# Kernel optimization log

Hardware: AMD Instinct MI355X
Metric: run time of the kernel (lower is better)

Reference implementation:

```python
import math
import jax, jax.numpy as jnp
from jax import lax

D_MODEL = 1024
BATCH = 8
SEQ = 2048
DEPTH = 4

CHUNK = 64
Q_BLOCK = 128
N_MEM = 256
EPS = 1e-6
F32 = jnp.float32

GLA_HEADS = 4
GLA_DK = 32
GLA_DV = 64
GLA_GATE_RANK = 16
GLA_GATE_TAU = 16.0
GLA_QK = GLA_HEADS * GLA_DK
GLA_V = GLA_HEADS * GLA_DV
S5_GROUPS = 16
S5_GROUP_CH = 16
S5_STATE = 64
S5_WIDTH = S5_GROUPS * S5_GROUP_CH
S5_DT_MIN = 1e-3
S5_DT_MAX = 1e-1
FOX_HEADS = 8
FOX_DH = 64
FOX_W = FOX_HEADS * FOX_DH
XA_HEADS = 4
XA_DH = D_MODEL // XA_HEADS
D_FF = 2816
N_BRANCH = 3
IN_SIZES = (GLA_QK, GLA_QK, GLA_V, GLA_V, GLA_GATE_RANK, S5_WIDTH, FOX_W, FOX_W, FOX_W, FOX_HEADS, N_BRANCH * D_MODEL)
D_IN = GLA_QK + GLA_QK + GLA_V + GLA_V + GLA_GATE_RANK + S5_WIDTH + 3 * FOX_W + FOX_HEADS + N_BRANCH * D_MODEL


def rms_norm(x, g):
    xf = x.astype(F32)
    y = xf * lax.rsqrt(jnp.mean(xf * xf, axis=-1, keepdims=True) + EPS)
    return (y * g.astype(F32)).astype(x.dtype)


def swiglu(h, w_gu, w_down):
    gate, up = jnp.split(h @ w_gu, 2, axis=-1)
    return (jax.nn.silu(gate) * up) @ w_down


def split_cols(p, sizes):
    outs, off = [], 0
    for s in sizes:
        outs.append(p[..., off:off + s])
        off += s
    return outs


def gla_chunked(q, k, v, log_a):
    b, l, h, dk = q.shape
    dv = v.shape[-1]
    n = l // CHUNK

    def to_chunks(t):
        return t.astype(F32).reshape(b, n, CHUNK, h, t.shape[-1]).transpose(0, 3, 1, 2, 4)

    qc = to_chunks(q) * (dk ** -0.5)
    kc = to_chunks(k)
    vc = to_chunks(v)
    g = jnp.cumsum(to_chunks(log_a), axis=3)
    g_last = g[:, :, :, -1:, :]
    eg, ieg = jnp.exp(g), jnp.exp(-g)
    q_fwd = qc * eg
    a_fwd = jnp.einsum('bhnid,bhnjd->bhnij', q_fwd, kc * ieg)
    a_bwd = jnp.einsum('bhnid,bhnjd->bhnij', qc * ieg, kc * eg)
    lower = jnp.tril(jnp.ones((CHUNK, CHUNK), dtype=bool))
    attn = jnp.where(lower, a_fwd, a_bwd)
    o_intra = jnp.einsum('bhnij,bhnje->bhnie', attn, vc)
    ds = jnp.einsum('bhncd,bhnce->nbhde', kc * jnp.exp(g_last - g), vc)
    decay = jnp.exp(g_last[:, :, :, 0, :]).transpose(2, 0, 1, 3)

    def step(s, inp):
        d, dsn = inp
        return d[..., None] * s + dsn, s

    _, s_prev = lax.scan(step, jnp.zeros((b, h, dk, dv), F32), (decay, ds))
    o_inter = jnp.einsum('bhncd,nbhde->bhnce', q_fwd, s_prev)
    o = (o_intra + o_inter).transpose(0, 2, 3, 1, 4).reshape(b, l, h, dv)
    return o.astype(v.dtype)


def s5_ssm(u, a_re, a_im, log_dt, b_re, b_im, c_re, c_im, d_skip):
    bsz, l, _ = u.shape
    uf = u.astype(F32).reshape(bsz, l, S5_GROUPS, S5_GROUP_CH)
    lam_re = jnp.minimum(a_re.astype(F32), -1e-4)
    lam_im = a_im.astype(F32)
    dt = jnp.exp(log_dt.astype(F32))[:, None]
    mag = jnp.exp(lam_re * dt)
    ab_re = mag * jnp.cos(lam_im * dt)
    ab_im = mag * jnp.sin(lam_im * dt)
    den = lam_re * lam_re + lam_im * lam_im
    z_re = ((ab_re - 1.0) * lam_re + ab_im * lam_im) / den
    z_im = (ab_im * lam_re - (ab_re - 1.0) * lam_im) / den
    br, bi = b_re.astype(F32), b_im.astype(F32)
    bb_re = z_re[..., None] * br - z_im[..., None] * bi
    bb_im = z_re[..., None] * bi + z_im[..., None] * br
    bu_re = jnp.einsum('gph,blgh->blgp', bb_re, uf)
    bu_im = jnp.einsum('gph,blgh->blgp', bb_im, uf)

    def combine(e1, e2):
        a1r, a1i, b1r, b1i = e1
        a2r, a2i, b2r, b2i = e2
        return (a2r * a1r - a2i * a1i, a2r * a1i + a2i * a1r,
                a2r * b1r - a2i * b1i + b2r, a2r * b1i + a2i * b1r + b2i)

    shp = bu_re.shape
    _, _, x_re, x_im = lax.associative_scan(
        combine, (jnp.broadcast_to(ab_re, shp), jnp.broadcast_to(ab_im, shp), bu_re, bu_im), axis=1)
    y = (jnp.einsum('ghp,blgp->blgh', c_re.astype(F32), x_re)
         - jnp.einsum('ghp,blgp->blgh', c_im.astype(F32), x_im))
    y = y + d_skip.astype(F32).reshape(S5_GROUPS, S5_GROUP_CH) * uf
    return y.reshape(bsz, l, S5_WIDTH).astype(u.dtype)


def forgetting_attention(q, k, v, log_f):
    b, l, h, dh = q.shape
    fcum = jnp.cumsum(log_f, axis=1).transpose(0, 2, 1)
    qh, kh, vh = (t.transpose(0, 2, 1, 3) for t in (q, k, v))
    scale = dh ** -0.5
    neg = jnp.finfo(F32).min
    outs = []
    for i in range(l // Q_BLOCK):
        s0, s1 = i * Q_BLOCK, (i + 1) * Q_BLOCK
        logits = (jnp.einsum('bhqd,bhkd->bhqk', qh[:, :, s0:s1], kh[:, :, :s1]).astype(F32) * scale
                  + fcum[:, :, s0:s1, None] - fcum[:, :, None, :s1])
        mask = (s0 + jnp.arange(Q_BLOCK))[:, None] >= jnp.arange(s1)[None, :]
        p = jax.nn.softmax(jnp.where(mask, logits, neg), axis=-1)
        outs.append(jnp.einsum('bhqk,bhkd->bhqd', p.astype(vh.dtype), vh[:, :, :s1]))
    o = jnp.concatenate(outs, axis=2)
    return o.transpose(0, 2, 1, 3).reshape(b, l, h * dh)


def hybrid_mixer(h, w_in, gla_gate_w, gla_gate_b, gla_norm_g, w_gla_up,
                 s5_a_re, s5_a_im, s5_log_dt, s5_b_re, s5_b_im, s5_c_re, s5_c_im, s5_d,
                 s5_glu_w, s5_glu_b, w_s5_up, fox_f_b, w_fox_up, w_mix_out):
    b, l, _ = h.shape
    (gq, gk, gv, gr, gdown, su, fq, fk, fv, ff, gates) = split_cols(h @ w_in, IN_SIZES)
    log_a = jax.nn.log_sigmoid((gdown @ gla_gate_w + gla_gate_b).astype(F32)) / GLA_GATE_TAU
    o = gla_chunked(gq.reshape(b, l, GLA_HEADS, GLA_DK), gk.reshape(b, l, GLA_HEADS, GLA_DK),
                    gv.reshape(b, l, GLA_HEADS, GLA_DV), log_a.reshape(b, l, GLA_HEADS, GLA_DK))
    o = rms_norm(o, gla_norm_g.reshape(GLA_HEADS, GLA_DV)).reshape(b, l, GLA_V)
    gla_out = (o * jax.nn.silu(gr)) @ w_gla_up
    y = jax.nn.gelu(s5_ssm(su, s5_a_re, s5_a_im, s5_log_dt, s5_b_re, s5_b_im, s5_c_re, s5_c_im, s5_d))
    s5_out = (y * jax.nn.sigmoid(y @ s5_glu_w + s5_glu_b)) @ w_s5_up
    log_f = jax.nn.log_sigmoid(ff.astype(F32) + fox_f_b.astype(F32))
    fo = forgetting_attention(fq.reshape(b, l, FOX_HEADS, FOX_DH), fk.reshape(b, l, FOX_HEADS, FOX_DH),
                              fv.reshape(b, l, FOX_HEADS, FOX_DH), log_f)
    fox_out = fo @ w_fox_up
    g = jax.nn.sigmoid(gates.reshape(b, l, N_BRANCH, D_MODEL))
    mix = g[:, :, 0] * gla_out + g[:, :, 1] * s5_out + g[:, :, 2] * fox_out
    return mix @ w_mix_out


def memory_cross_attention(h, mem_n, w_q, w_kv, w_o):
    b, l, _ = h.shape
    m = mem_n.shape[1]
    q = (h @ w_q).reshape(b, l, XA_HEADS, XA_DH)
    k, v = jnp.split(mem_n @ w_kv, 2, axis=-1)
    k = k.reshape(b, m, XA_HEADS, XA_DH)
    v = v.reshape(b, m, XA_HEADS, XA_DH)
    logits = jnp.einsum('blhd,bmhd->bhlm', q, k).astype(F32) * (XA_DH ** -0.5)
    p = jax.nn.softmax(logits, axis=-1)
    o = jnp.einsum('bhlm,bmhd->blhd', p.astype(v.dtype), v).reshape(b, l, D_MODEL)
    return o @ w_o


def _normal(key, shape, scale):
    return jax.random.normal(key, shape, F32) * scale


def _gain(key, shape):
    return 1.0 + 0.02 * jax.random.normal(key, shape, F32)


def setup_inputs(seed: int = 0) -> dict:
    key = jax.random.key(seed)
    ks = list(jax.random.split(key, 48))
    L, D, P, G, HC = DEPTH, D_MODEL, S5_STATE, S5_GROUPS, S5_GROUP_CH
    inp = {}
    inp['x'] = _normal(ks[0], (BATCH, SEQ, D), 1.0)
    inp['mem'] = _normal(ks[1], (BATCH, N_MEM, D), 1.0)
    inp['ffn1_pre_g'] = _gain(ks[2], (L, D))
    inp['ffn1_w_gu'] = _normal(ks[3], (L, D, 2 * D_FF), D ** -0.5)
    inp['ffn1_w_down'] = _normal(ks[4], (L, D_FF, D), D_FF ** -0.5)
    inp['ffn1_post_g'] = _gain(ks[5], (L, D))
    inp['mix_pre_g'] = _gain(ks[6], (L, D))
    inp['w_in'] = _normal(ks[7], (L, D, D_IN), D ** -0.5)
    inp['gla_gate_w'] = _normal(ks[8], (L, GLA_GATE_RANK, GLA_QK), GLA_GATE_RANK ** -0.5)
    inp['gla_gate_b'] = _normal(ks[9], (L, GLA_QK), 0.1)
    inp['gla_norm_g'] = _gain(ks[10], (L, GLA_V))
    inp['w_gla_up'] = _normal(ks[11], (L, GLA_V, D), GLA_V ** -0.5)
    inp['s5_a_re'] = -0.5 + _normal(ks[12], (L, G, P), 0.01)
    inp['s5_a_im'] = jnp.pi * jnp.arange(P, dtype=F32) + _normal(ks[13], (L, G, P), 0.01)
    inp['s5_log_dt'] = jax.random.uniform(ks[14], (L, G), F32, math.log(S5_DT_MIN), math.log(S5_DT_MAX))
    inp['s5_b_re'] = _normal(ks[15], (L, G, P, HC), (HC ** -0.5) * math.sqrt(0.5))
    inp['s5_b_im'] = _normal(ks[16], (L, G, P, HC), (HC ** -0.5) * math.sqrt(0.5))
    inp['s5_c_re'] = _normal(ks[17], (L, G, HC, P), (P ** -0.5) * math.sqrt(0.5))
    inp['s5_c_im'] = _normal(ks[18], (L, G, HC, P), (P ** -0.5) * math.sqrt(0.5))
    inp['s5_d'] = _normal(ks[19], (L, S5_WIDTH), 1.0)
    inp['s5_glu_w'] = _normal(ks[20], (L, S5_WIDTH, S5_WIDTH), S5_WIDTH ** -0.5)
    inp['s5_glu_b'] = _normal(ks[21], (L, S5_WIDTH), 0.01)
    inp['w_s5_up'] = _normal(ks[22], (L, S5_WIDTH, D), S5_WIDTH ** -0.5)
    inp['fox_f_b'] = 2.0 + _normal(ks[23], (L, FOX_HEADS), 0.1)
    inp['w_fox_up'] = _normal(ks[24], (L, FOX_W, D), FOX_W ** -0.5)
    inp['w_mix_out'] = _normal(ks[25], (L, D, D), D ** -0.5)
    inp['mix_post_g'] = _gain(ks[26], (L, D))
    inp['xa_pre_g'] = _gain(ks[27], (L, D))
    inp['xa_mem_g'] = _gain(ks[28], (L, D))
    inp['xa_w_q'] = _normal(ks[29], (L, D, D), D ** -0.5)
    inp['xa_w_kv'] = _normal(ks[30], (L, D, 2 * D), D ** -0.5)
    inp['xa_w_o'] = _normal(ks[31], (L, D, D), D ** -0.5)
    inp['xa_post_g'] = _gain(ks[32], (L, D))
    inp['ffn2_pre_g'] = _gain(ks[33], (L, D))
    inp['ffn2_w_gu'] = _normal(ks[34], (L, D, 2 * D_FF), D ** -0.5)
    inp['ffn2_w_down'] = _normal(ks[35], (L, D_FF, D), D_FF ** -0.5)
    inp['ffn2_post_g'] = _gain(ks[36], (L, D))
    return inp


def reference(x, mem, ffn1_pre_g, ffn1_w_gu, ffn1_w_down, ffn1_post_g,
              mix_pre_g, w_in, gla_gate_w, gla_gate_b, gla_norm_g, w_gla_up,
              s5_a_re, s5_a_im, s5_log_dt, s5_b_re, s5_b_im, s5_c_re, s5_c_im, s5_d,
              s5_glu_w, s5_glu_b, w_s5_up, fox_f_b, w_fox_up, w_mix_out, mix_post_g,
              xa_pre_g, xa_mem_g, xa_w_q, xa_w_kv, xa_w_o, xa_post_g,
              ffn2_pre_g, ffn2_w_gu, ffn2_w_down, ffn2_post_g):
    for l in range(DEPTH):
        h = rms_norm(x, ffn1_pre_g[l])
        x = x + 0.5 * rms_norm(swiglu(h, ffn1_w_gu[l], ffn1_w_down[l]), ffn1_post_g[l])
        h = rms_norm(x, mix_pre_g[l])
# ... rest of the reference not shown
```

## Files before the change

kernel.hip:

```cpp
#include <hip/hip_runtime.h>
#include <hip/hip_cooperative_groups.h>
#include <cstdio>
#include <cstdint>
namespace cg = cooperative_groups;
namespace pg8 {
#define PG8_LAS __attribute__((address_space(3)))
typedef unsigned short bf16_t;
typedef short bf16x8 __attribute__((ext_vector_type(8)));
typedef float f32x4 __attribute__((ext_vector_type(4)));
typedef unsigned u32x4 __attribute__((ext_vector_type(4)));
constexpr int BM = 256, BK = 64, HALF = 128, HTB = HALF * BK * 2  , STAGE_BYTES = 8 * HTB, NXCD = 8, WGM = 8;

__host__ __device__ __forceinline__ int lds_byte(int r, int c) { const int st = (r >> 4) * 2 + (c >> 5), rr = r & 15, cc = c & 31, ob = rr * 64 + cc * 2; return st * 1024 + (ob ^ (((ob >> 9) & 1) << 5)); }
__host__ __device__ __forceinline__ void stage_rc(int b, int& R, int& C) { const int st = b / 1024, sb = b % 1024, swz = sb ^ (((sb >> 9) & 1) << 5); R = (st >> 1) * 16 + swz / 64; C = (st & 1) * 32 + (swz % 64) / 2; }
__host__ __device__ __forceinline__ int perm32(int rho) { const int n = rho >> 4, i = rho & 15; return 8 * (i >> 2) + 4 * n + (i & 3); }

struct Unit { int pm, pn; };
struct Gemm { const bf16_t* A; const bf16_t* Bt; int M, N, K; };

struct StaticOrder {
    int nM, nN, nwg, G, c;
    __host__ __device__ void init(int M, int N, int G_, int c_) { nM = M / BM; nN = N / BM; nwg = nM * nN; G = G_; c = c_; }
    __host__ __device__ bool next(int i, Unit& u) const {
        const long L = (long)i * G + c; if (L >= nwg) return false;
// ... 170 lines not shown
            PG8_WAIT_V(6); PG8_BAR; PG8_MMA(1, 1, At, B1); PG8_BAR;
            }
        }
        if constexpr (ALIGN_EPI) { if (wr == 0) PG8_BAR; }
        if constexpr (!Epi::AFTER_DRAIN) { int l2_; asm volatile("v_mbcnt_lo_u32_b32 %0, -1, 0\n\tv_mbcnt_hi_u32_b32 %0, -1, %0" : "=v"(l2_)); E(acc, cur, wr, wc, l2_ & 15, l2_ >> 4); S.done(cur); }
        if (!has_next) break;
#pragma unroll
        for (int a = 0; a < 2; ++a)
#pragma unroll
            for (int b = 0; b < 2; ++b)
#pragma unroll
                for (int m = 0; m < 4; ++m)
#pragma unroll
                    for (int n = 0; n < 2; ++n) acc[a][b][m][n] = (f32x4){0.f, 0.f, 0.f, 0.f};
        cur = nxt; cA = nA; cB = nB; ++ui;
        if constexpr (ALIGN_EPI) { if (wr == 1) PG8_BAR; }
    }
    PG8_WAIT_V(0);
    if constexpr (!ALIGN_EPI) { if (wr == 0) PG8_BAR; }
    PG8_BAR;
    if constexpr (Epi::AFTER_DRAIN) { E.fused(acc, cur, wr, wc, fr, fq, lds, wid, lane); S.done(cur); }
#undef PG8_SA
#undef PG8_SB
#undef PG8_STAGE
#undef PG8_LDA
#undef PG8_LDB
#undef PG8_MMA
#undef PG8_WAIT_V
#undef PG8_WAIT_L
#undef PG8_BAR
#undef PG8_SCHED
}
}
#ifndef REP_S5A
#define REP_S5A 1
#endif
#ifndef REP_GLAA
#define REP_GLAA 1
#endif
#ifndef REP_FOX
#define REP_FOX 1
#endif
#ifndef REP_S5C
#define REP_S5C 1
#endif
#ifndef REP_GLAC
#define REP_GLAC 1
#endif
#ifndef REP_MIXA
#define REP_MIXA 1
#endif
#ifndef REP_MIXC
#define REP_MIXC 1
#endif
#ifndef REP_XA
#define REP_XA 1
#endif
#ifndef REP_CONV
#define REP_CONV 1
#endif
#ifndef REP_ROW
#define REP_ROW 0
#endif
#ifndef EN_S5A
#define EN_S5A 1
#endif
// ... 39 lines not shown
static_assert(WS_P + (size_t)MTOK * LDP * 2 <= WS_H, "P fits");
constexpr size_t S5P_ABAR = 0, S5P_A64 = 8192, S5P_BBAR = 16384, S5P_CMAT = 16384 + 131072;

struct Params { const float* in[37]; float* out; unsigned char* ws; };

__device__ __forceinline__ unsigned f2bf(float f) { unsigned u = __builtin_bit_cast(unsigned, f); return (u + 0x7fffu + ((u >> 16) & 1u)) >> 16; }
__device__ __forceinline__ unsigned pk2(float lo, float hi) { return f2bf(lo) | (f2bf(hi) << 16); }
__device__ __forceinline__ float bf2f(unsigned h) { return __uint_as_float(h << 16); }
__device__ __forceinline__ float bflo(unsigned w) { return __uint_as_float(w << 16); }
__device__ __forceinline__ float bfhi(unsigned w) { return __uint_as_float(w & 0xffff0000u); }
#define LDS_WAIT() asm volatile("s_waitcnt lgkmcnt(0)" ::: "memory")
__device__ __forceinline__ float wave_sum(float v) {
#pragma unroll
    for (int o = 1; o < 64; o <<= 1) v += __shfl_xor(v, o);
    return v;
}
__device__ __forceinline__ float logsig(float z) { return fminf(z, 0.f) - logf(1.0f + expf(-fabsf(z))); }
__device__ __forceinline__ float sigmoidf_(float x) { return 1.0f / (1.0f + __expf(-x)); }
__device__ __forceinline__ float gelu_tanh(float x) { const float z = 0.7978845608028654f * (x + 0.044715f * x * x * x); const float t = 1.0f - 2.0f / (__expf(2.0f * z) + 1.0f); return 0.5f * x * (1.0f + t); }

__device__ __forceinline__ int srccol(int kind, int j) {
    if (kind == 0) return j;
    if (kind == 1) { const int pn = j >> 8, r = j & 255; return r < 128 ? 128 * pn + r : 2816 + 128 * pn + (r - 128); }
    if (j < 768) return j;
    if (j < 1024) return 784 + (j - 768);
    if (j < 2560) return 1040 + (j - 1024);
    if (j < 2576) return 768 + (j - 2560);
    if (j < 2584) return 2576 + (j - 2576);
    if (j < 2816) return -1;
    return 2584 + (j - 2816);
}
__device__ __forceinline__ void transpose_item(const float* W, int K, int Nsrc, int Ndst, int kind, bf16* WT, float* scr, int item, int lane) {
    const int nblk = Ndst / 32, kb = item / nblk, nb = item % nblk, k0 = 64 * kb, n0 = 32 * nb;
    const int sc = srccol(kind, n0 + (lane & 31));
#pragma unroll 8
    for (int i = 0; i < 32; ++i) { const int kk = 2 * i + (lane >> 5); scr[kk * 33 + (lane & 31)] = sc >= 0 ? W[(size_t)(k0 + kk) * Nsrc + sc] : 0.f; }
    LDS_WAIT();
    const int c = lane & 7;
#pragma unroll
    for (int j = 0; j < 4; ++j) { const int n = (lane >> 3) + 8 * j; const float* s = scr + (8 * c) * 33 + n;
        v4u o; o.x = pk2(s[0 * 33], s[1 * 33]); o.y = pk2(s[2 * 33], s[3 * 33]); o.z = pk2(s[4 * 33], s[5 * 33]); o.w = pk2(s[6 * 33], s[7 * 33]);
        *(v4u*)(WT + (size_t)(n0 + n) * K + k0 + 8 * c) = o; }
    LDS_WAIT();
}
struct ConvJob { int in_idx; int K, Nsrc, Ndst, kind; size_t wo; };
__device__ __forceinline__ void convert_weights(unsigned char* ws, const float* const* tab, int l, char* lds, int gw, int NGW, int wave, int lane) {
    float* scr = (float*)(lds + wave * 8448);
    bf16* Wb = (bf16*)(ws + WS_W);
    const int  jin[13]  = {3, 4, 7, 11, 22, 24, 20, 25, 29, 30, 31, 34, 35};
    const int  jK[13]   = {1024, 2816, 1024, 256, 256, 512, 256, 1024, 1024, 1024, 1024, 1024, 2816};
    const int  jNs[13]  = {5632, 1024, D_IN, 1024, 1024, 1024, 256, 1024, 1024, 2048, 1024, 5632, 1024};
    const int  jNd[13]  = {5632, 1024, 5888, 1024, 1024, 1024, 256, 1024, 1024, 2048, 1024, 5632, 1024};
    const int  jkind[13]= {1, 0, 2, 0, 0, 0, 0, 0, 0, 0, 0, 1, 0};
    const size_t jwo[13]= {WO_GU1, WO_DOWN1, WO_IN, WO_GLAUP, WO_S5UP, WO_FOXUP, WO_GLU, WO_MIXOUT, WO_Q, WO_KV, WO_O, WO_GU2, WO_DOWN2};
    int base = 0;
#pragma unroll
    for (int j = 0; j < 13; ++j) {
        const int K = jK[j], Ns = jNs[j], Nd = jNd[j];
        const int nitems = (K / 64) * (Nd / 32);
        const float* W = tab[jin[j]] + (size_t)l * K * Ns;
        int first = (gw - (base % NGW) + NGW) % NGW;
        for (int it = first; it < nitems; it += NGW) transpose_item(W, K, Ns, Nd, jkind[j], Wb + jwo[j], scr, it, lane);
        base += nitems;
    }
}
__device__ __forceinline__ void s5_prep(unsigned char* ws, const float* const* tab, int l, int gtid, int GT) {
    unsigned char* sp = ws + WS_S5P;
    float2* ABAR = (float2*)(sp + S5P_ABAR); float2* A64 = (float2*)(sp + S5P_A64); float2* BBAR = (float2*)(sp + S5P_BBAR); bf16* CMAT = (bf16*)(sp + S5P_CMAT);
    const float* a_re = tab[12] + l * 1024; const float* a_im = tab[13] + l * 1024; const float* log_dt = tab[14] + l * 16;
// ... 22 lines not shown
    }
}
template <bool HASY, bool HASX, bool HASH>
__device__ __forceinline__ void rowop(const float* xin, float* xout, const bf16* Y, const float* postg, float coef, const float* preg, bf16* H, int nrows, int gw, int NGW, int lane) {
    for (int m = gw; m < nrows; m += NGW) {
        const f32x4* xr = (const f32x4*)(xin + (size_t)m * DM) + lane;
        f32x4 v[4];
#pragma unroll
        for (int j = 0; j < 4; ++j) v[j] = xr[64 * j];
        if (HASY) {
            const v2u* yr = (const v2u*)(Y + (size_t)m * DM) + lane; f32x4 y[4]; float s = 0.f;
#pragma unroll
            for (int j = 0; j < 4; ++j) { const v2u w = yr[64 * j]; y[j] = (f32x4){bflo(w.x), bfhi(w.x), bflo(w.y), bfhi(w.y)}; s += (y[j].x * y[j].x + y[j].y * y[j].y) + (y[j].z * y[j].z + y[j].w * y[j].w); }
            const float r = coef / sqrtf(wave_sum(s) * (1.0f / DM) + EPS);
#pragma unroll
            for (int j = 0; j < 4; ++j) { const f32x4 g = ((const f32x4*)postg)[lane + 64 * j]; v[j] += y[j] * g * r; }
        }
        if (HASX) { f32x4* xo = (f32x4*)(xout + (size_t)m * DM) + lane;
#pragma unroll
            for (int j = 0; j < 4; ++j) xo[64 * j] = v[j]; }
        if (HASH) {
            float s2 = 0.f;
#pragma unroll
            for (int j = 0; j < 4; ++j) s2 += (v[j].x * v[j].x + v[j].y * v[j].y) + (v[j].z * v[j].z + v[j].w * v[j].w);
            const float r2 = 1.0f / sqrtf(wave_sum(s2) * (1.0f / DM) + EPS);
            v2u* ho = (v2u*)(H + (size_t)m * DM) + lane;
#pragma unroll
            for (int j = 0; j < 4; ++j) { const f32x4 g = ((const f32x4*)preg)[lane + 64 * j]; v2u w; w.x = pk2(v[j].x * r2 * g.x, v[j].y * r2 * g.y); w.y = pk2(v[j].z * r2 * g.z, v[j].w * r2 * g.w); ho[64 * j] = w; }
        }
    }
}
template <int DH, bool FOX>
__device__ __forceinline__ void attn_unit(char* lds, const bf16* Qp, int ldq, const bf16* Kp, int ldk, const bf16* Vp, int ldv, bf16* Op, int ldo,
                                          int qpos0, int nkt, const float* Fc, float scale, int tid) {
    constexpr int KS = DH + 8, VS = 72, NPASS = DH / 64, CPR = DH / 8;
    bf16* Ks = (bf16*)lds; bf16* Vt = Ks + 64 * KS;
    const int lane = tid & 63, wave = tid >> 6, li = lane & 15, qd = lane >> 4;
    bf16x8 qf[DH / 32];
    { const bf16* qrow = Qp + (size_t)(wave * 16 + li) * ldq;
#pragma unroll
      for (int ks = 0; ks < DH / 32; ++ks) qf[ks] = *(const bf16x8*)(qrow + 32 * ks + 8 * qd); }
    const int qpos = qpos0 + wave * 16 + li;
    float Fq = 0.f; if (FOX) Fq = Fc[qpos];
    f32x4 oacc[DH / 16];
#pragma unroll
    for (int i = 0; i < DH / 16; ++i) oacc[i] = (f32x4){0.f, 0.f, 0.f, 0.f};
    float mrun = -INFINITY, lsum = 0.f;
    v4u kreg[NPASS], vreg[NPASS];
#pragma unroll
    for (int ps = 0; ps < NPASS; ++ps) { const int c = tid + NTHR * ps, key = c / CPR, dc = c % CPR;
        kreg[ps] = *(const v4u*)(Kp + (size_t)key * ldk + dc * 8); vreg[ps] = *(const v4u*)(Vp + (size_t)key * ldv + dc * 8); }
    for (int kt = 0; kt < nkt; ++kt) {
        __syncthreads();
#pragma unroll
        for (int ps = 0; ps < NPASS; ++ps) { const int c = tid + NTHR * ps, key = c / CPR, dc = c % CPR;
            *(v4u*)(Ks + key * KS + dc * 8) = kreg[ps];
            const v4u vv = vreg[ps];
            bf16* vt = Vt + (dc * 8) * VS + key;
            vt[0 * VS] = (bf16)(vv.x & 0xffffu); vt[1 * VS] = (bf16)(vv.x >> 16); vt[2 * VS] = (bf16)(vv.y & 0xffffu); vt[3 * VS] = (bf16)(vv.y >> 16);
            vt[4 * VS] = (bf16)(vv.z & 0xffffu); vt[5 * VS] = (bf16)(vv.z >> 16); vt[6 * VS] = (bf16)(vv.w & 0xffffu); vt[7 * VS] = (bf16)(vv.w >> 16); }
        __syncthreads();
        if (kt + 1 < nkt) {
#pragma unroll
            for (int ps = 0; ps < NPASS; ++ps) { const int c = tid + NTHR * ps, key = (kt + 1) * 64 + c / CPR, dc = c % CPR;
                kreg[ps] = *(const v4u*)(Kp + (size_t)key * ldk + dc * 8); vreg[ps] = *(const v4u*)(Vp + (size_t)key * ldv + dc * 8); }
        }
        f32x4 s[4];
#pragma unroll
        for (int kb = 0; kb < 4; ++kb) { s[kb] = (f32x4){0.f, 0.f, 0.f, 0.f};
#pragma unroll
            for (int ks = 0; ks < DH / 32; ++ks) { const bf16x8 a = *(const bf16x8*)(Ks + (16 * kb + li) * KS + 32 * ks + 8 * qd); s[kb] = __builtin_amdgcn_mfma_f32_16x16x32_bf16(a, qf[ks], s[kb], 0, 0, 0); } }
        float tmax = -INFINITY;
#pragma unroll
        for (int kb = 0; kb < 4; ++kb)
#pragma unroll
            for (int i = 0; i < 4; ++i) { const int key = kt * 64 + 16 * kb + 4 * qd + i; float v = s[kb][i] * scale;
                if (FOX) { v += Fq - Fc[key]; if (key > qpos) v = -INFINITY; }
                s[kb][i] = v; tmax = fmaxf(tmax, v); }
        tmax = fmaxf(tmax, __shfl_xor(tmax, 16)); tmax = fmaxf(tmax, __shfl_xor(tmax, 32));
        const float mnew = fmaxf(mrun, tmax);
        const float alpha = __expf(mrun - mnew);
        mrun = mnew;
        float psum = 0.f;
#pragma unroll
        for (int kb = 0; kb < 4; ++kb)
#pragma unroll
            for (int i = 0; i < 4; ++i) { const float e = __expf(s[kb][i] - mnew); s[kb][i] = e; psum += e; }
        lsum = lsum * alpha + psum;
#pragma unroll
        for (int i = 0; i < DH / 16; ++i) oacc[i] *= alpha;
        bf16x8 pf[2];
#pragma unroll
        for (int kk = 0; kk < 2; ++kk) { v4u w; w.x = pk2(s[2 * kk][0], s[2 * kk][1]); w.y = pk2(s[2 * kk][2], s[2 * kk][3]); w.z = pk2(s[2 * kk + 1][0], s[2 * kk + 1][1]); w.w = pk2(s[2 * kk + 1][2], s[2 * kk + 1][3]);
            pf[kk] = __builtin_bit_cast(bf16x8, w); }
#pragma unroll
        for (int db = 0; db < DH / 16; ++db)
#pragma unroll
            for (int kk = 0; kk < 2; ++kk) { const bf16* vp = Vt + (16 * db + li) * VS + 32 * kk + 4 * qd;
                const v2u lo = *(const v2u*)vp, hi = *(const v2u*)(vp + 16);
                v4u w; w.x = lo.x; w.y = lo.y; w.z = hi.x; w.w = hi.y;
                oacc[db] = __builtin_amdgcn_mfma_f32_16x16x32_bf16(__builtin_bit_cast(bf16x8, w), pf[kk], oacc[db], 0, 0, 0); }
    }
    lsum += __shfl_xor(lsum, 16); lsum += __shfl_xor(lsum, 32);
    const float inv = 1.0f / lsum;
    bf16* orow = Op + (size_t)(wave * 16 + li) * ldo + 4 * qd;
#pragma unroll
    for (int db = 0; db < DH / 16; ++db) { v2u w; w.x = pk2(oacc[db][0] * inv, oacc[db][1] * inv); w.y = pk2(oacc[db][2] * inv, oacc[db][3] * inv); *(v2u*)(orow + 16 * db) = w; }
}
__device__ __forceinline__ void fox_cumsum(const bf16* P, int b, int h, float fb, float* Fc, float* red, int tid) {
    const int lane = tid & 63, wave = tid >> 6;
    float lf[4];
#pragma unroll
    for (int i = 0; i < 4; ++i) { const float z = bf2f(P[(size_t)(b * SEQ + 4 * tid + i) * LDP + PC_FF + h]) + fb; lf[i] = logsig(z); }
    const float loc = (lf[0] + lf[1]) + (lf[2] + lf[3]);
    float inc = loc;
#pragma unroll
    for (int o = 1; o < 64; o <<= 1) { const float t = __shfl_up(inc, o); if (lane >= o) inc += t; }
    __syncthreads();
    if (lane == 63) red[wave] = inc;
    __syncthreads();
    float off = inc - loc;
    for (int w = 0; w < wave; ++w) off += red[w];
    float run = off;
#pragma unroll
    for (int i = 0; i < 4; ++i) { run += lf[i]; Fc[4 * tid + i] = run; }
    __syncthreads();
}
__device__ __forceinline__ void s5_load_u(const bf16* P, int row0, int g, float* us, int lane) {
    const v4u* src = (const v4u*)(P + (size_t)(row0 + lane) * LDP + PC_SU + g * 16);
    const v4u a = src[0], c = src[1];
    f32x4* dst = (f32x4*)(us + lane * 16);
    dst[0] = (f32x4){bflo(a.x), bfhi(a.x), bflo(a.y), bfhi(a.y)}; dst[1] = (f32x4){bflo(a.z), bfhi(a.z), bflo(a.w), bfhi(a.w)};
    dst[2] = (f32x4){bflo(c.x), bfhi(c.x), bflo(c.y), bfhi(c.y)}; dst[3] = (f32x4){bflo(c.z), bfhi(c.z), bflo(c.w), bfhi(c.w)};
    LDS_WAIT();
}
__device__ __forceinline__ void s5_bu(const float* us, int t, const float (&bre)[16], const float (&bim)[16], float& bur, float& bui) {
    const f32x4* up = (const f32x4*)(us + t * 16);
    bur = 0.f; bui = 0.f;
#pragma unroll
    for (int q = 0; q < 4; ++q) { const f32x4 u4 = up[q];
#pragma unroll
        for (int j = 0; j < 4; ++j) { bur += bre[4 * q + j] * u4[j]; bui += bim[4 * q + j] * u4[j]; } }
}
__device__ __forceinline__ void s5_passA(unsigned char* ws, const float* const* tab, char* lds, int gw, int NGW, int wave, int lane) {
    const bf16* P = (const bf16*)(ws + WS_P);
    const float2* ABAR = (const float2*)(ws + WS_S5P + S5P_ABAR); const float2* BBAR = (const float2*)(ws + WS_S5P + S5P_BBAR);
    float* L = (float*)(ws + WS_S5L);
    float* us = (float*)(lds + wave * 4096);
    for (int u = gw; u < 4096; u += NGW) {
        const int n = u & 31, g = (u >> 5) & 15, b = u >> 9;
        LDS_WAIT();
        s5_load_u(P, b * SEQ + n * 64, g, us, lane);
        float bre[16], bim[16];
#pragma unroll
        for (int h = 0; h < 16; ++h) { const float2 v = BBAR[(g * 64 + lane) * 16 + h]; bre[h] = v.x; bim[h] = v.y; }
        const float2 ab = ABAR[g * 64 + lane];
        float xr = 0.f, xi = 0.f;
        for (int t = 0; t < 64; ++t) { float bur, bui; s5_bu(us, t, bre, bim, bur, bui);
// ... 286 lines not shown
#define Wb ((bf16*)(ws + WS_W))
#define P ((bf16*)(ws + WS_P))
#define ACT ((bf16*)(ws + WS_P))
#define H ((bf16*)(ws + WS_H))
#define Y ((float*)(ws + WS_Y))
#define YB ((bf16*)(ws + WS_Y))
#define BRG ((bf16*)(ws + WS_BRG))
#define BRS ((bf16*)(ws + WS_BRS))
#define BRF ((bf16*)(ws + WS_BRF))
#define MIXB ((bf16*)(ws + WS_MIXB))
#define Qb ((bf16*)(ws + WS_Q))
#define XO ((bf16*)(ws + WS_XO))
#define KV ((bf16*)(ws + WS_KV))
#define MEMN ((bf16*)(ws + WS_MEMN))
#define X ((float*)tab[37])

#define GEMM(EpiT, epi, Ap, Bp, Mv, Nv, Kv) do { pg8::Gemm g_{(const pg8::bf16_t*)(Ap), (const pg8::bf16_t*)(Bp), (Mv), (Nv), (Kv)}; int bid_ = bid; const int G_ = G; asm volatile("" : "+s"(bid_)); pg8::StaticOrder S_; S_.init((Mv), (Nv), G_, bid_); \
        TIDS(); pg8::gemm_phase<EpiT, pg8::StaticOrder, true, true>(ldsg, g_, S_, epi, tid); __syncthreads(); } while (0)

    { PTRS(); TIDS();
#if EN_CONV
      convert_weights(ws, tab, 0, lds, gw, NGW, wave, lane);
      s5_prep(ws, tab, 0, bid * NTHR + tid, G * NTHR);
#if REP_CONV > 1
      convert_weights(ws, tab, 0, lds, gw, NGW, wave, lane);
#endif
#endif
      rowop<false, false, true>(tab[1], nullptr, nullptr, nullptr, 0.f, tab[28], MEMN, MMEM, gw, NGW, lane);
      rowop<false, true, true>(tab[0], X, nullptr, nullptr, 0.f, tab[2], H, MTOK, gw, NGW, lane); }
    GSYNC();

    for (int l = 0; l < DEPTH; ++l) {
        { PTRS(); pg8::EpiSwiGLU e{ACT, DFF}; GEMM(pg8::EpiSwiGLU, e, H, Wb + WO_GU1, MTOK, 5632, 1024); }
        GSYNC();
        { PTRS(); pg8::EpiBf16 e{YB, DM}; GEMM(pg8::EpiBf16, e, ACT, Wb + WO_DOWN1, MTOK, 1024, DFF); }
        GSYNC();
        { PTRS(); TIDS(); rowop<true, true, true>(X, X, YB, tab[5] + l * DM, 0.5f, tab[6] + l * DM, H, MTOK, gw, NGW, lane); }
#if REP_ROW
        { PTRS(); TIDS(); rowop<true, true, true>(X, (float*)(ws + WS_P), YB, tab[5] + l * DM, 0.5f, tab[6] + l * DM, (bf16*)(ws + WS_P + 64 * MiB), MTOK, gw, NGW, lane); }
#endif
        GSYNC();
        { PTRS(); pg8::EpiBf16 e{P, LDP}; GEMM(pg8::EpiBf16, e, H, Wb + WO_IN, MTOK, LDP, 1024); }
        { PTRS(); pg8::EpiBf16 e{KV, 2048}; GEMM(pg8::EpiBf16, e, MEMN, Wb + WO_KV, MMEM, 2048, 1024); }
        GSYNC();
        for (int rep_ = 0; rep_ < REP_MIXA; ++rep_) {
#if EN_S5A
        for (int r2_ = 0; r2_ < REP_S5A; ++r2_) { PTRS(); TIDS(); s5_passA(ws, tab, lds, gw, NGW, wave, lane); }
#endif
#if EN_GLAA
        for (int r2_ = 0; r2_ < REP_GLAA; ++r2_) { PTRS(); TIDS(); for (int u = bid; u < 256; u += G) gla_passA(ws, tab, l, lds, u, tid); }
#endif
#if EN_FOX
        for (int r2_ = 0; r2_ < REP_FOX; ++r2_) { PTRS(); TIDS();
          for (int pr = bid; pr < 512; pr += G) {
            const int bh = pr >> 3, pp = pr & 7, b = bh >> 3, h = bh & 7;
            float* Fc = (float*)(lds + 24576); float* red = (float*)(lds + 24576 + 8192);
            __syncthreads();
            fox_cumsum(P, b, h, tab[23][l * 8 + h], Fc, red, tid);
            for (int hf = 0; hf < 2; ++hf) { const int qb = hf ? 15 - pp : pp;
                const size_t rq = (size_t)(b * SEQ + qb * 128);
                attn_unit<64, true>(lds, P + rq * LDP + PC_FQ + h * 64, LDP, P + (size_t)(b * SEQ) * LDP + PC_FK + h * 64, LDP, P + (size_t)(b * SEQ) * LDP + PC_FV + h * 64, LDP,
                                    BRF + rq * 512 + h * 64, 512, qb * 128, 2 * qb + 2, Fc, 0.125f, tid); }
          } }
#endif
        }
        GSYNC();
        for (int rep_ = 0; rep_ < REP_MIXC; ++rep_) {
#if EN_S5C
        for (int r2_ = 0; r2_ < REP_S5C; ++r2_) { PTRS(); TIDS(); for (int u = bid; u < 256; u += G) s5_passC(ws, tab, l, lds, u, tid); }
#endif
#if EN_GLAC
        for (int r2_ = 0; r2_ < REP_GLAC; ++r2_) { PTRS(); TIDS(); for (int u = bid; u < 256; u += G) gla_passC_mfma(ws, tab, l, lds, u, tid); }
#endif
        }
        GSYNC();
        { PTRS(); pg8::EpiMerge<0> e{Y, MIXB, P + PC_GATE, LDP}; GEMM(pg8::EpiMerge<0>, e, BRG, Wb + WO_GLAUP, MTOK, 1024, 256); }
        { PTRS(); pg8::EpiMerge<1> e{Y, MIXB, P + PC_GATE + 1024, LDP}; GEMM(pg8::EpiMerge<1>, e, BRS, Wb + WO_S5UP, MTOK, 1024, 256); }
        { PTRS(); pg8::EpiMerge<2> e{Y, MIXB, P + PC_GATE + 2048, LDP}; GEMM(pg8::EpiMerge<2>, e, BRF, Wb + WO_FOXUP, MTOK, 1024, 512); }
        GSYNC();
        { PTRS(); pg8::EpiBf16 e{YB, DM}; GEMM(pg8::EpiBf16, e, MIXB, Wb + WO_MIXOUT, MTOK, 1024, 1024); }
        GSYNC();
        { PTRS(); TIDS(); rowop<true, true, true>(X, X, YB, tab[26] + l * DM, 1.0f, tab[27] + l * DM, H, MTOK, gw, NGW, lane); }
#if REP_ROW
        { PTRS(); TIDS(); rowop<true, true, true>(X, (float*)(ws + WS_P), YB, tab[26] + l * DM, 1.0f, tab[27] + l * DM, (bf16*)(ws + WS_P + 64 * MiB), MTOK, gw, NGW, lane); }
#endif
        GSYNC();
        { PTRS(); pg8::EpiBf16 e{Qb, DM}; GEMM(pg8::EpiBf16, e, H, Wb + WO_Q, MTOK, 1024, 1024); }
        GSYNC();
#if EN_XA
        for (int rep_ = 0; rep_ < REP_XA; ++rep_)
        { PTRS(); TIDS();
          for (int u = bid; u < 512; u += G) { const int qb = u & 15, hd = (u >> 4) & 3, b = u >> 6;
            const size_t rq = (size_t)(b * SEQ + qb * 128);
            attn_unit<256, false>(lds, Qb + rq * DM + hd * 256, DM, KV + (size_t)(b * NMEM) * 2048 + hd * 256, 2048, KV + (size_t)(b * NMEM) * 2048 + 1024 + hd * 256, 2048,
                                  XO + rq * DM + hd * 256, DM, 0, 4, nullptr, 0.0625f, tid); } }
#endif
        GSYNC();
        { PTRS(); pg8::EpiBf16 e{YB, DM}; GEMM(pg8::EpiBf16, e, XO, Wb + WO_O, MTOK, 1024, 1024); }
        GSYNC();
        { PTRS(); TIDS(); rowop<true, true, true>(X, X, YB, tab[32] + l * DM, 1.0f, tab[33] + l * DM, H, MTOK, gw, NGW, lane); }
#if REP_ROW
        { PTRS(); TIDS(); rowop<true, true, true>(X, (float*)(ws + WS_P), YB, tab[32] + l * DM, 1.0f, tab[33] + l * DM, (bf16*)(ws + WS_P + 64 * MiB), MTOK, gw, NGW, lane); }
#endif
        GSYNC();
        { PTRS(); pg8::EpiSwiGLU e{ACT, DFF}; GEMM(pg8::EpiSwiGLU, e, H, Wb + WO_GU2, MTOK, 5632, 1024); }
        GSYNC();
        { PTRS(); pg8::EpiBf16 e{YB, DM}; GEMM(pg8::EpiBf16, e, ACT, Wb + WO_DOWN2, MTOK, 1024, DFF); }
        GSYNC();
        if (l + 1 < DEPTH) {
            { PTRS(); TIDS(); rowop<true, true, true>(X, X, YB, tab[36] + l * DM, 0.5f, tab[2] + (l + 1) * DM, H, MTOK, gw, NGW, lane); }
#if REP_ROW
            { PTRS(); TIDS(); rowop<true, true, true>(X, (float*)(ws + WS_P), YB, tab[36] + l * DM, 0.5f, tab[2] + (l + 1) * DM, (bf16*)(ws + WS_P + 64 * MiB), MTOK, gw, NGW, lane); }
#endif
            __syncthreads();
            { PTRS(); TIDS();
#if EN_CONV
              convert_weights(ws, tab, l + 1, lds, gw, NGW, wave, lane);
              s5_prep(ws, tab, l + 1, bid * NTHR + tid, G * NTHR);
#if REP_CONV > 1
              convert_weights(ws, tab, l + 1, lds, gw, NGW, wave, lane);
#endif
#endif
              rowop<false, false, true>(tab[1], nullptr, nullptr, nullptr, 0.f, tab[28] + (l + 1) * DM, MEMN, MMEM, gw, NGW, lane); }
            GSYNC();
        } else {
            { PTRS(); TIDS(); rowop<true, true, false>(X, X, YB, tab[36] + l * DM, 0.5f, nullptr, nullptr, MTOK, gw, NGW, lane); }
        }
    }
}

extern "C" void kernel_launch(void* const* d_in, const int* in_sizes, int n_in, void* d_out, int out_size, void* d_ws, size_t ws_size, hipStream_t stream) {
    static int grid = 0;
    if (grid == 0) {
        if (n_in != 37 || out_size != MTOK * DM || ws_size < WS_END) { fprintf(stderr, "kernel_launch: unexpected shapes (n_in %d out %d ws %zu need %zu)\n", n_in, out_size, ws_size, (size_t)WS_END); grid = -1; return; }
        int dev = 0, cus = 0, per_cu = 0;
        hipGetDevice(&dev); hipDeviceGetAttribute(&cus, hipDeviceAttributeMultiprocessorCount, dev);
        if (hipFuncSetAttribute((const void*)fwd_mega, hipFuncAttributeMaxDynamicSharedMemorySize, LDS_BYTES) != hipSuccess) { fprintf(stderr, "kernel_launch: hipFuncSetAttribute failed\n"); grid = -1; return; }
        hipOccupancyMaxActiveBlocksPerMultiprocessor(&per_cu, (const void*)fwd_mega, NTHR, LDS_BYTES);
        (void)hipGetLastError();
        if (per_cu < 1) { fprintf(stderr, "kernel_launch: occupancy query says %d blocks/CU\n", per_cu); }
// ... 12 lines not shown
```

Measured before the change: 7.627 ms.

## Optimize attention unit with exp2 softmax, folded FoX bias, deeper K/V prefetch

Attention is reworked in several ways. The softmax scale and log2(e) are folded into Q, and the FoX cumulative-forget bias is pre-scaled into log2 space and used as the MFMA accumulator init, so the loop can use native exp2. Causal masking now runs only on diagonal tiles. The key loop is unrolled by two with double-buffered register prefetch of K/V for the DH=64 case. The weight transpose load also moves to vectorised float4 reads. Default-off REP_* timing repetition macros are added as well. Folding scale into bf16 Q adds a small rounding risk, and the extra prefetch buffers raise register pressure.

```diff
diff --git a/kernel.hip b/kernel.hip
--- a/kernel.hip
+++ b/kernel.hip
@@ -226,6 +226,21 @@
 #undef PG8_SCHED
 }
 }
+#ifndef REP_GU
+#define REP_GU 1
+#endif
+#ifndef REP_DOWN
+#define REP_DOWN 1
+#endif
+#ifndef REP_IN
+#define REP_IN 1
+#endif
+#ifndef REP_MERGE
+#define REP_MERGE 1
+#endif
+#ifndef REP_SQ
+#define REP_SQ 1
+#endif
 #ifndef REP_S5A
 #define REP_S5A 1
 #endif
@@ -331,9 +346,12 @@
 }
 __device__ __forceinline__ void transpose_item(const float* W, int K, int Nsrc, int Ndst, int kind, bf16* WT, float* scr, int item, int lane) {
     const int nblk = Ndst / 32, kb = item / nblk, nb = item % nblk, k0 = 64 * kb, n0 = 32 * nb;
-    const int sc = srccol(kind, n0 + (lane & 31));
-#pragma unroll 8
-    for (int i = 0; i < 32; ++i) { const int kk = 2 * i + (lane >> 5); scr[kk * 33 + (lane & 31)] = sc >= 0 ? W[(size_t)(k0 + kk) * Nsrc + sc] : 0.f; }
+    const int nn = 4 * (lane & 7), sc = srccol(kind, n0 + nn);
+    f32x4 v[8];
+#pragma unroll
+    for (int i = 0; i < 8; ++i) { const int kk = 8 * i + (lane >> 3); v[i] = sc >= 0 ? *(const f32x4*)(W + (size_t)(k0 + kk) * Nsrc + sc) : (f32x4){0.f, 0.f, 0.f, 0.f}; }
+#pragma unroll
+    for (int i = 0; i < 8; ++i) { const int kk = 8 * i + (lane >> 3); float* d = scr + kk * 33 + nn; d[0] = v[i][0]; d[1] = v[i][1]; d[2] = v[i][2]; d[3] = v[i][3]; }
     LDS_WAIT();
     const int c = lane & 7;
 #pragma unroll
@@ -422,60 +440,63 @@
 }
 template <int DH, bool FOX>
 __device__ __forceinline__ void attn_unit(char* lds, const bf16* Qp, int ldq, const bf16* Kp, int ldk, const bf16* Vp, int ldv, bf16* Op, int ldo,
-                                          int qpos0, int nkt, const float* Fc, float scale, int tid) {
+                                          int qpos0, int nkt, int mask_from, const float* Fc, float scale, int tid) {
     constexpr int KS = DH + 8, VS = 72, NPASS = DH / 64, CPR = DH / 8;
     bf16* Ks = (bf16*)lds; bf16* Vt = Ks + 64 * KS;
     const int lane = tid & 63, wave = tid >> 6, li = lane & 15, qd = lane >> 4;
     bf16x8 qf[DH / 32];
     { const bf16* qrow = Qp + (size_t)(wave * 16 + li) * ldq;
 #pragma unroll
-      for (int ks = 0; ks < DH / 32; ++ks) qf[ks] = *(const bf16x8*)(qrow + 32 * ks + 8 * qd); }
+      for (int ks = 0; ks < DH / 32; ++ks) { const v4u w = *(const v4u*)(qrow + 32 * ks + 8 * qd); const float qs = scale * 1.4426950408889634f;
+          v4u o; o.x = pk2(bflo(w.x) * qs, bfhi(w.x) * qs); o.y = pk2(bflo(w.y) * qs, bfhi(w.y) * qs); o.z = pk2(bflo(w.z) * qs, bfhi(w.z) * qs); o.w = pk2(bflo(w.w) * qs, bfhi(w.w) * qs);
+          qf[ks] = __builtin_bit_cast(bf16x8, o); } }
     const int qpos = qpos0 + wave * 16 + li;
-    float Fq = 0.f; if (FOX) Fq = Fc[qpos];
     f32x4 oacc[DH / 16];
 #pragma unroll
     for (int i = 0; i < DH / 16; ++i) oacc[i] = (f32x4){0.f, 0.f, 0.f, 0.f};
     float mrun = -INFINITY, lsum = 0.f;
-    v4u kreg[NPASS], vreg[NPASS];
-#pragma unroll
-    for (int ps = 0; ps < NPASS; ++ps) { const int c = tid + NTHR * ps, key = c / CPR, dc = c % CPR;
-        kreg[ps] = *(const v4u*)(Kp + (size_t)key * ldk + dc * 8); vreg[ps] = *(const v4u*)(Vp + (size_t)key * ldv + dc * 8); }
-    for (int kt = 0; kt < nkt; ++kt) {
+    v4u kregA[NPASS], vregA[NPASS], kregB[NPASS], vregB[NPASS];
+#define ATTN_PREFETCH(KR, VR, T) do { if ((T) < nkt) { _Pragma("unroll") for (int ps = 0; ps < NPASS; ++ps) { const int c = tid + NTHR * ps, key = (T) * 64 + c / CPR, dc = c % CPR; \
+        KR[ps] = *(const v4u*)(Kp + (size_t)key * ldk + dc * 8); VR[ps] = *(const v4u*)(Vp + (size_t)key * ldv + dc * 8); } } } while (0)
+    constexpr int PD = (DH == 64) ? 2 : 1;
+    auto& kreg2 = *(PD == 2 ? &kregB : &kregA); auto& vreg2 = *(PD == 2 ? &vregB : &vregA);
+    ATTN_PREFETCH(kregA, vregA, 0);
+    if (PD == 2) ATTN_PREFETCH(kregB, vregB, 1);
+    for (int kt2 = 0; kt2 < nkt; kt2 += 2) {
+#define KR kregA
+#define VR vregA
+      { const int kt = kt2;
         __syncthreads();
 #pragma unroll
         for (int ps = 0; ps < NPASS; ++ps) { const int c = tid + NTHR * ps, key = c / CPR, dc = c % CPR;
-            *(v4u*)(Ks + key * KS + dc * 8) = kreg[ps];
-            const v4u vv = vreg[ps];
+            *(v4u*)(Ks + key * KS + dc * 8) = KR[ps];
+            const v4u vv = VR[ps];
             bf16* vt = Vt + (dc * 8) * VS + key;
             vt[0 * VS] = (bf16)(vv.x & 0xffffu); vt[1 * VS] = (bf16)(vv.x >> 16); vt[2 * VS] = (bf16)(vv.y & 0xffffu); vt[3 * VS] = (bf16)(vv.y >> 16);
             vt[4 * VS] = (bf16)(vv.z & 0xffffu); vt[5 * VS] = (bf16)(vv.z >> 16); vt[6 * VS] = (bf16)(vv.w & 0xffffu); vt[7 * VS] = (bf16)(vv.w >> 16); }
         __syncthreads();
-        if (kt + 1 < nkt) {
-#pragma unroll
-            for (int ps = 0; ps < NPASS; ++ps) { const int c = tid + NTHR * ps, key = (kt + 1) * 64 + c / CPR, dc = c % CPR;
-                kreg[ps] = *(const v4u*)(Kp + (size_t)key * ldk + dc * 8); vreg[ps] = *(const v4u*)(Vp + (size_t)key * ldv + dc * 8); }
-        }
+        ATTN_PREFETCH(KR, VR, kt + PD);
         f32x4 s[4];
 #pragma unroll
-        for (int kb = 0; kb < 4; ++kb) { s[kb] = (f32x4){0.f, 0.f, 0.f, 0.f};
+        for (int kb = 0; kb < 4; ++kb) { s[kb] = FOX ? *(const f32x4*)(Fc + kt * 64 + 16 * kb + 4 * qd) : (f32x4){0.f, 0.f, 0.f, 0.f};
 #pragma unroll
             for (int ks = 0; ks < DH / 32; ++ks) { const bf16x8 a = *(const bf16x8*)(Ks + (16 * kb + li) * KS + 32 * ks + 8 * qd); s[kb] = __builtin_amdgcn_mfma_f32_16x16x32_bf16(a, qf[ks], s[kb], 0, 0, 0); } }
         float tmax = -INFINITY;
 #pragma unroll
         for (int kb = 0; kb < 4; ++kb)
 #pragma unroll
-            for (int i = 0; i < 4; ++i) { const int key = kt * 64 + 16 * kb + 4 * qd + i; float v = s[kb][i] * scale;
-                if (FOX) { v += Fq - Fc[key]; if (key > qpos) v = -INFINITY; }
-                s[kb][i] = v; tmax = fmaxf(tmax, v); }
+            for (int i = 0; i < 4; ++i) { float v = s[kb][i];
+                if (FOX && kt >= mask_from) { const int key = kt * 64 + 16 * kb + 4 * qd + i; if (key > qpos) v = -INFINITY; s[kb][i] = v; }
+                tmax = fmaxf(tmax, v); }
         tmax = fmaxf(tmax, __shfl_xor(tmax, 16)); tmax = fmaxf(tmax, __shfl_xor(tmax, 32));
         const float mnew = fmaxf(mrun, tmax);
-        const float alpha = __expf(mrun - mnew);
+        const float alpha = __builtin_amdgcn_exp2f(mrun - mnew);
         mrun = mnew;
         float psum = 0.f;
 #pragma unroll
         for (int kb = 0; kb < 4; ++kb)
 #pragma unroll
-            for (int i = 0; i < 4; ++i) { const float e = __expf(s[kb][i] - mnew); s[kb][i] = e; psum += e; }
+            for (int i = 0; i < 4; ++i) { const float e = __builtin_amdgcn_exp2f(s[kb][i] - mnew); s[kb][i] = e; psum += e; }
         lsum = lsum * alpha + psum;
 #pragma unroll
         for (int i = 0; i < DH / 16; ++i) oacc[i] *= alpha;
@@ -490,7 +511,62 @@
                 const v2u lo = *(const v2u*)vp, hi = *(const v2u*)(vp + 16);
                 v4u w; w.x = lo.x; w.y = lo.y; w.z = hi.x; w.w = hi.y;
                 oacc[db] = __builtin_amdgcn_mfma_f32_16x16x32_bf16(__builtin_bit_cast(bf16x8, w), pf[kk], oacc[db], 0, 0, 0); }
-    }
+      }
+#undef KR
+#undef VR
+#define KR kreg2
+#define VR vreg2
+      { const int kt = kt2 + 1;
+        __syncthreads();
+#pragma unroll
+        for (int ps = 0; ps < NPASS; ++ps) { const int c = tid + NTHR * ps, key = c / CPR, dc = c % CPR;
+            *(v4u*)(Ks + key * KS + dc * 8) = KR[ps];
+            const v4u vv = VR[ps];
+            bf16* vt = Vt + (dc * 8) * VS + key;
+            vt[0 * VS] = (bf16)(vv.x & 0xffffu); vt[1 * VS] = (bf16)(vv.x >> 16); vt[2 * VS] = (bf16)(vv.y & 0xffffu); vt[3 * VS] = (bf16)(vv.y >> 16);
+            vt[4 * VS] = (bf16)(vv.z & 0xffffu); vt[5 * VS] = (bf16)(vv.z >> 16); vt[6 * VS] = (bf16)(vv.w & 0xffffu); vt[7 * VS] = (bf16)(vv.w >> 16); }
+        __syncthreads();
+        ATTN_PREFETCH(KR, VR, kt + PD);
+        f32x4 s[4];
+#pragma unroll
+        for (int kb = 0; kb < 4; ++kb) { s[kb] = FOX ? *(const f32x4*)(Fc + kt * 64 + 16 * kb + 4 * qd) : (f32x4){0.f, 0.f, 0.f, 0.f};
+#pragma unroll
+            for (int ks = 0; ks < DH / 32; ++ks) { const bf16x8 a = *(const bf16x8*)(Ks + (16 * kb + li) * KS + 32 * ks + 8 * qd); s[kb] = __builtin_amdgcn_mfma_f32_16x16x32_bf16(a, qf[ks], s[kb], 0, 0, 0); } }
+        float tmax = -INFINITY;
+#pragma unroll
+        for (int kb = 0; kb < 4; ++kb)
+#pragma unroll
+            for (int i = 0; i < 4; ++i) { float v = s[kb][i];
+                if (FOX && kt >= mask_from) { const int key = kt * 64 + 16 * kb + 4 * qd + i; if (key > qpos) v = -INFINITY; s[kb][i] = v; }
+                tmax = fmaxf(tmax, v); }
+        tmax = fmaxf(tmax, __shfl_xor(tmax, 16)); tmax = fmaxf(tmax, __shfl_xor(tmax, 32));
+        const float mnew = fmaxf(mrun, tmax);
+        const float alpha = __builtin_amdgcn_exp2f(mrun - mnew);
+        mrun = mnew;
+        float psum = 0.f;
+#pragma unroll
+        for (int kb = 0; kb < 4; ++kb)
+#pragma unroll
+            for (int i = 0; i < 4; ++i) { const float e = __builtin_amdgcn_exp2f(s[kb][i] - mnew); s[kb][i] = e; psum += e; }
+        lsum = lsum * alpha + psum;
+#pragma unroll
+        for (int i = 0; i < DH / 16; ++i) oacc[i] *= alpha;
+        bf16x8 pf[2];
+#pragma unroll
+        for (int kk = 0; kk < 2; ++kk) { v4u w; w.x = pk2(s[2 * kk][0], s[2 * kk][1]); w.y = pk2(s[2 * kk][2], s[2 * kk][3]); w.z = pk2(s[2 * kk + 1][0], s[2 * kk + 1][1]); w.w = pk2(s[2 * kk + 1][2], s[2 * kk + 1][3]);
+            pf[kk] = __builtin_bit_cast(bf16x8, w); }
+#pragma unroll
+        for (int db = 0; db < DH / 16; ++db)
+#pragma unroll
+            for (int kk = 0; kk < 2; ++kk) { const bf16* vp = Vt + (16 * db + li) * VS + 32 * kk + 4 * qd;
+                const v2u lo = *(const v2u*)vp, hi = *(const v2u*)(vp + 16);
+                v4u w; w.x = lo.x; w.y = lo.y; w.z = hi.x; w.w = hi.y;
+                oacc[db] = __builtin_amdgcn_mfma_f32_16x16x32_bf16(__builtin_bit_cast(bf16x8, w), pf[kk], oacc[db], 0, 0, 0); }
+      }
+#undef KR
+#undef VR
+    }
+#undef ATTN_PREFETCH
     lsum += __shfl_xor(lsum, 16); lsum += __shfl_xor(lsum, 32);
     const float inv = 1.0f / lsum;
     bf16* orow = Op + (size_t)(wave * 16 + li) * ldo + 4 * qd;
@@ -513,7 +589,7 @@
     for (int w = 0; w < wave; ++w) off += red[w];
     float run = off;
 #pragma unroll
-    for (int i = 0; i < 4; ++i) { run += lf[i]; Fc[4 * tid + i] = run; }
+    for (int i = 0; i < 4; ++i) { run += lf[i]; Fc[4 * tid + i] = -run * 1.4426950408889634f; }
     __syncthreads();
 }
 __device__ __forceinline__ void s5_load_u(const bf16* P, int row0, int g, float* us, int lane) {
@@ -866,8 +942,14 @@
 
     for (int l = 0; l < DEPTH; ++l) {
         { PTRS(); pg8::EpiSwiGLU e{ACT, DFF}; GEMM(pg8::EpiSwiGLU, e, H, Wb + WO_GU1, MTOK, 5632, 1024); }
+#if REP_GU > 1
+        { PTRS(); pg8::EpiSwiGLU e{ACT, DFF}; GEMM(pg8::EpiSwiGLU, e, H, Wb + WO_GU1, MTOK, 5632, 1024); }
+#endif
         GSYNC();
         { PTRS(); pg8::EpiBf16 e{YB, DM}; GEMM(pg8::EpiBf16, e, ACT, Wb + WO_DOWN1, MTOK, 1024, DFF); }
+#if REP_DOWN > 1
+        { PTRS(); pg8::EpiBf16 e{YB, DM}; GEMM(pg8::EpiBf16, e, ACT, Wb + WO_DOWN1, MTOK, 1024, DFF); }
+#endif
         GSYNC();
         { PTRS(); TIDS(); rowop<true, true, true>(X, X, YB, tab[5] + l * DM, 0.5f, tab[6] + l * DM, H, MTOK, gw, NGW, lane); }
 #if REP_ROW
@@ -875,7 +957,13 @@
 #endif
         GSYNC();
         { PTRS(); pg8::EpiBf16 e{P, LDP}; GEMM(pg8::EpiBf16, e, H, Wb + WO_IN, MTOK, LDP, 1024); }
+#if REP_IN > 1
+        { PTRS(); pg8::EpiBf16 e{P, LDP}; GEMM(pg8::EpiBf16, e, H, Wb + WO_IN, MTOK, LDP, 1024); }
+#endif
         { PTRS(); pg8::EpiBf16 e{KV, 2048}; GEMM(pg8::EpiBf16, e, MEMN, Wb + WO_KV, MMEM, 2048, 1024); }
+#if REP_IN > 1
+        { PTRS(); pg8::EpiBf16 e{KV, 2048}; GEMM(pg8::EpiBf16, e, MEMN, Wb + WO_KV, MMEM, 2048, 1024); }
+#endif
         GSYNC();
         for (int rep_ = 0; rep_ < REP_MIXA; ++rep_) {
 #if EN_S5A
@@ -894,7 +982,7 @@
             for (int hf = 0; hf < 2; ++hf) { const int qb = hf ? 15 - pp : pp;
                 const size_t rq = (size_t)(b * SEQ + qb * 128);
                 attn_unit<64, true>(lds, P + rq * LDP + PC_FQ + h * 64, LDP, P + (size_t)(b * SEQ) * LDP + PC_FK + h * 64, LDP, P + (size_t)(b * SEQ) * LDP + PC_FV + h * 64, LDP,
-                                    BRF + rq * 512 + h * 64, 512, qb * 128, 2 * qb + 2, Fc, 0.125f, tid); }
+                                    BRF + rq * 512 + h * 64, 512, qb * 128, 2 * qb + 2, 2 * qb, Fc, 0.125f, tid); }
           } }
 #endif
         }
@@ -911,8 +999,16 @@
         { PTRS(); pg8::EpiMerge<0> e{Y, MIXB, P + PC_GATE, LDP}; GEMM(pg8::EpiMerge<0>, e, BRG, Wb + WO_GLAUP, MTOK, 1024, 256); }
         { PTRS(); pg8::EpiMerge<1> e{Y, MIXB, P + PC_GATE + 1024, LDP}; GEMM(pg8::EpiMerge<1>, e, BRS, Wb + WO_S5UP, MTOK, 1024, 256); }
         { PTRS(); pg8::EpiMerge<2> e{Y, MIXB, P + PC_GATE + 2048, LDP}; GEMM(pg8::EpiMerge<2>, e, BRF, Wb + WO_FOXUP, MTOK, 1024, 512); }
+#if REP_MERGE > 1
+        { PTRS(); pg8::EpiMerge<0> e{Y, MIXB, P + PC_GATE, LDP}; GEMM(pg8::EpiMerge<0>, e, BRG, Wb + WO_GLAUP, MTOK, 1024, 256); }
+        { PTRS(); pg8::EpiMerge<1> e{Y, MIXB, P + PC_GATE + 1024, LDP}; GEMM(pg8::EpiMerge<1>, e, BRS, Wb + WO_S5UP, MTOK, 1024, 256); }
+        { PTRS(); pg8::EpiMerge<2> e{Y, MIXB, P + PC_GATE + 2048, LDP}; GEMM(pg8::EpiMerge<2>, e, BRF, Wb + WO_FOXUP, MTOK, 1024, 512); }
+#endif
         GSYNC();
         { PTRS(); pg8::EpiBf16 e{YB, DM}; GEMM(pg8::EpiBf16, e, MIXB, Wb + WO_MIXOUT, MTOK, 1024, 1024); }
+#if REP_SQ > 1
+        { PTRS(); pg8::EpiBf16 e{YB, DM}; GEMM(pg8::EpiBf16, e, MIXB, Wb + WO_MIXOUT, MTOK, 1024, 1024); }
+#endif
         GSYNC();
         { PTRS(); TIDS(); rowop<true, true, true>(X, X, YB, tab[26] + l * DM, 1.0f, tab[27] + l * DM, H, MTOK, gw, NGW, lane); }
 #if REP_ROW
@@ -920,6 +1016,9 @@
 #endif
         GSYNC();
         { PTRS(); pg8::EpiBf16 e{Qb, DM}; GEMM(pg8::EpiBf16, e, H, Wb + WO_Q, MTOK, 1024, 1024); }
+#if REP_SQ > 1
+        { PTRS(); pg8::EpiBf16 e{Qb, DM}; GEMM(pg8::EpiBf16, e, H, Wb + WO_Q, MTOK, 1024, 1024); }
+#endif
         GSYNC();
 #if EN_XA
         for (int rep_ = 0; rep_ < REP_XA; ++rep_)
@@ -927,10 +1026,13 @@
           for (int u = bid; u < 512; u += G) { const int qb = u & 15, hd = (u >> 4) & 3, b = u >> 6;
             const size_t rq = (size_t)(b * SEQ + qb * 128);
             attn_unit<256, false>(lds, Qb + rq * DM + hd * 256, DM, KV + (size_t)(b * NMEM) * 2048 + hd * 256, 2048, KV + (size_t)(b * NMEM) * 2048 + 1024 + hd * 256, 2048,
-                                  XO + rq * DM + hd * 256, DM, 0, 4, nullptr, 0.0625f, tid); } }
+                                  XO + rq * DM + hd * 256, DM, 0, 4, 0, nullptr, 0.0625f, tid); } }
 #endif
         GSYNC();
         { PTRS(); pg8::EpiBf16 e{YB, DM}; GEMM(pg8::EpiBf16, e, XO, Wb + WO_O, MTOK, 1024, 1024); }
+#if REP_SQ > 1
+        { PTRS(); pg8::EpiBf16 e{YB, DM}; GEMM(pg8::EpiBf16, e, XO, Wb + WO_O, MTOK, 1024, 1024); }
+#endif
         GSYNC();
         { PTRS(); TIDS(); rowop<true, true, true>(X, X, YB, tab[32] + l * DM, 1.0f, tab[33] + l * DM, H, MTOK, gw, NGW, lane); }
 #if REP_ROW
@@ -938,8 +1040,14 @@
 #endif
         GSYNC();
         { PTRS(); pg8::EpiSwiGLU e{ACT, DFF}; GEMM(pg8::EpiSwiGLU, e, H, Wb + WO_GU2, MTOK, 5632, 1024); }
+#if REP_GU > 1
+        { PTRS(); pg8::EpiSwiGLU e{ACT, DFF}; GEMM(pg8::EpiSwiGLU, e, H, Wb + WO_GU2, MTOK, 5632, 1024); }
+#endif
         GSYNC();
         { PTRS(); pg8::EpiBf16 e{YB, DM}; GEMM(pg8::EpiBf16, e, ACT, Wb + WO_DOWN2, MTOK, 1024, DFF); }
+#if REP_DOWN > 1
+        { PTRS(); pg8::EpiBf16 e{YB, DM}; GEMM(pg8::EpiBf16, e, ACT, Wb + WO_DOWN2, MTOK, 1024, DFF); }
+#endif
         GSYNC();
         if (l + 1 < DEPTH) {
             { PTRS(); TIDS(); rowop<true, true, true>(X, X, YB, tab[36] + l * DM, 0.5f, tab[2] + (l + 1) * DM, H, MTOK, gw, NGW, lane); }
```

Result: faster. 7.290 ms (-4.4%).
